# Performance work log

Measured on AMD Instinct MI355X. Metric: run time of the kernel, lower is better.

The kernel has to match this reference:

```python
import jax, jax.numpy as jnp
from jax import lax

D_MODEL = 4096
BATCH = 4
SEQ = 2048
DEPTH = 2
DEC_BATCH = 32
DEC_SEQ = 1

N_MIXERS = 2
WINDOW = 128
ATTN_HEAD_DIM = 64
N_Q_HEADS = D_MODEL // ATTN_HEAD_DIM
N_KV_HEADS = N_Q_HEADS // 8
Q_PER_KV = N_Q_HEADS // N_KV_HEADS
Q_DIM = N_Q_HEADS * ATTN_HEAD_DIM
KV_DIM = N_KV_HEADS * ATTN_HEAD_DIM
QKV_DIM = Q_DIM + 2 * KV_DIM
HGRN_EXPAND = 128
HGRN_HEADS = D_MODEL // HGRN_EXPAND
HGRN_KEY_DIM = HGRN_EXPAND
HGRN_VAL_DIM = D_MODEL // HGRN_HEADS
HGRN_CHUNK = 64
D_FF = -(-8 * D_MODEL // (3 * 256)) * 256
N_ATTN_LAYERS = (DEPTH + 1) // 2
N_HGRN_LAYERS = DEPTH // 2
RMS_EPS = 1e-5


def rmsnorm(x, w):
    xf = x.astype(jnp.float32)
    y = xf * lax.rsqrt(jnp.mean(xf * xf, axis=-1, keepdims=True) + RMS_EPS)
    return (y * w.astype(jnp.float32)).astype(x.dtype)


def sink_softmax_weights(s, sink):
    m = jnp.maximum(jnp.max(s, axis=-1, keepdims=True), sink)
    e = jnp.exp(s - m)
    den = jnp.sum(e, axis=-1, keepdims=True) + jnp.exp(sink - m)
    return e / den


def split_qkv(xn, w_qkv, b_qkv):
    B, L, _ = xn.shape
    qkv = xn @ w_qkv + b_qkv
    q = qkv[..., :Q_DIM].reshape(B, L, N_KV_HEADS, Q_PER_KV, ATTN_HEAD_DIM)
    k = qkv[..., Q_DIM:Q_DIM + KV_DIM].reshape(B, L, N_KV_HEADS, ATTN_HEAD_DIM)
    v = qkv[..., Q_DIM + KV_DIM:].reshape(B, L, N_KV_HEADS, ATTN_HEAD_DIM)
    return q, k, v


def swa_prompt(xn, w_qkv, b_qkv, sinks, w_o, b_o):
    B, S, _ = xn.shape
    NB = S // WINDOW
    q, k, v = split_qkv(xn, w_qkv, b_qkv)
    qb = q.reshape(B, NB, WINDOW, N_KV_HEADS, Q_PER_KV, ATTN_HEAD_DIM)
    kb = k.reshape(B, NB, WINDOW, N_KV_HEADS, ATTN_HEAD_DIM)
    vb = v.reshape(B, NB, WINDOW, N_KV_HEADS, ATTN_HEAD_DIM)
    zk = jnp.zeros_like(kb[:, :1])
    kk = jnp.concatenate([jnp.concatenate([zk, kb[:, :-1]], axis=1), kb], axis=2)
    vv = jnp.concatenate([jnp.concatenate([zk, vb[:, :-1]], axis=1), vb], axis=2)
    scale = ATTN_HEAD_DIM ** -0.5
    s = jnp.einsum('bnqhgd,bnkhd->bnhgqk', qb, kk, preferred_element_type=jnp.float32) * scale
    qi = jnp.arange(WINDOW)[:, None]
    kj = jnp.arange(2 * WINDOW)[None, :]
    diff = qi + WINDOW - kj
    band = (diff >= 0) & (diff < WINDOW)
    valid_key = (jnp.arange(NB)[:, None, None] > 0) | (kj >= WINDOW)[None]
    mask = band[None] & valid_key
    s = jnp.where(mask[None, :, None, None], s, -jnp.inf)
    sink = sinks.astype(jnp.float32).reshape(N_KV_HEADS, Q_PER_KV, 1, 1)
    p = sink_softmax_weights(s, sink)
    o = jnp.einsum('bnhgqk,bnkhd->bnqhgd', p, vv.astype(jnp.float32))
    o = o.reshape(B, S, Q_DIM).astype(xn.dtype)
    return o @ w_o + b_o, k[:, -WINDOW:], v[:, -WINDOW:]


def swa_sample(xn, ck, cv, w_qkv, b_qkv, sinks, w_o, b_o):
    B, L, _ = xn.shape
    q, k, v = split_qkv(xn, w_qkv, b_qkv)
    kk = jnp.concatenate([ck.astype(k.dtype), k], axis=1)
    vv = jnp.concatenate([cv.astype(v.dtype), v], axis=1)
    scale = ATTN_HEAD_DIM ** -0.5
    s = jnp.einsum('blhgd,bkhd->bhglk', q, kk, preferred_element_type=jnp.float32) * scale
    diff = (jnp.arange(L)[:, None] + WINDOW) - jnp.arange(WINDOW + L)[None, :]
    mask = (diff >= 0) & (diff < WINDOW)
    s = jnp.where(mask, s, -jnp.inf)
    sink = sinks.astype(jnp.float32).reshape(N_KV_HEADS, Q_PER_KV, 1, 1)
    p = sink_softmax_weights(s, sink)
    o = jnp.einsum('bhglk,bkhd->blhgd', p, vv.astype(jnp.float32))
    o = o.reshape(B, L, Q_DIM).astype(xn.dtype)
    return o @ w_o + b_o, kk[:, -WINDOW:], vv[:, -WINDOW:]


def gla_chunked(q, k, v, log_f, s0):
    B, L, H, K = q.shape
    V = v.shape[-1]
    C = HGRN_CHUNK if L % HGRN_CHUNK == 0 else L
    n = L // C

    def to_chunks(a):
        return a.reshape(B, n, C, H, a.shape[-1]).transpose(1, 0, 3, 2, 4)

    tri = jnp.tril(jnp.ones((C, C), dtype=bool))[:, :, None]

    def step(S, inp):
        qc, kc, vc, lc = inp
        b = jnp.cumsum(lc, axis=2)
        o_inter = jnp.einsum('bhck,bhkv->bhcv', qc * jnp.exp(b), S)
        diff = b[:, :, :, None, :] - b[:, :, None, :, :]
        decay = jnp.exp(jnp.where(tri, diff, -jnp.inf))
        A = jnp.einsum('bhtk,bhsk,bhtsk->bhts', qc, kc, decay)
        o_intra = jnp.einsum('bhts,bhsv->bhtv', A, vc)
        b_last = b[:, :, -1:, :]
        S_new = jnp.exp(b_last[:, :, 0, :])[..., None] * S + jnp.einsum(
            'bhck,bhcv->bhkv', kc * jnp.exp(b_last - b), vc)
        return S_new, o_inter + o_intra

    S_fin, o = lax.scan(step, s0, (to_chunks(q), to_chunks(k), to_chunks(v), to_chunks(log_f)))
    o = o.transpose(1, 0, 3, 2, 4).reshape(B, L, H, V)
    return o, S_fin


def hgrn2_mix(xn, s0, w_in, lb, norm_w, w_o):
    B, L, _ = xn.shape
    q, f, i, g = jnp.split(xn @ w_in, 4, axis=-1)
    q = jax.nn.silu(q.astype(jnp.float32)) * (HGRN_KEY_DIM ** -0.5)
    forget = lb + (1.0 - lb) * jax.nn.sigmoid(f.astype(jnp.float32))
    k = 1.0 - forget
    log_f = jnp.log(forget)
    hk = lambda a: a.reshape(B, L, HGRN_HEADS, HGRN_KEY_DIM)
    o, s_fin = gla_chunked(hk(q), hk(k), i.astype(jnp.float32).reshape(B, L, HGRN_HEADS, HGRN_VAL_DIM),
                           hk(log_f), s0.astype(jnp.float32))
    o = o * lax.rsqrt(jnp.mean(o * o, axis=-1, keepdims=True) + RMS_EPS) * norm_w.astype(jnp.float32)
    o = o.reshape(B, L, D_MODEL) * jax.nn.silu(g.astype(jnp.float32))
    return o.astype(xn.dtype) @ w_o, s_fin


def swiglu(xn, w_in, w_out):
    gate, up = jnp.split(xn @ w_in, 2, axis=-1)
    return (jax.nn.silu(gate) * up) @ w_out


def setup_inputs(seed: int = 0) -> dict:
    key = jax.random.key(seed)
    ks = jax.random.split(key, 24)
    nrm = lambda k, shape, sc: jax.random.normal(k, shape, jnp.float32) * sc
    D = D_MODEL
    return {
        "x_prompt": nrm(ks[0], (BATCH, SEQ, D), 1.0),
        "x_sample": nrm(ks[1], (DEC_BATCH, DEC_SEQ, D), 1.0),
        "cache_k": nrm(ks[2], (N_ATTN_LAYERS, DEC_BATCH, WINDOW, N_KV_HEADS, ATTN_HEAD_DIM), 1.0),
        "cache_v": nrm(ks[3], (N_ATTN_LAYERS, DEC_BATCH, WINDOW, N_KV_HEADS, ATTN_HEAD_DIM), 1.0),
        "state_hgrn": nrm(ks[4], (N_HGRN_LAYERS, DEC_BATCH, HGRN_HEADS, HGRN_KEY_DIM, HGRN_VAL_DIM), 0.3),
        "norm_mix": 1.0 + nrm(ks[5], (DEPTH, D), 0.02),
        "norm_ffn": 1.0 + nrm(ks[6], (DEPTH, D), 0.02),
        "norm_final": 1.0 + nrm(ks[7], (D,), 0.02),
        "attn_w_qkv": nrm(ks[8], (N_ATTN_LAYERS, D, QKV_DIM), D ** -0.5),
        "attn_b_qkv": nrm(ks[9], (N_ATTN_LAYERS, QKV_DIM), 0.02),
        "attn_sinks": nrm(ks[10], (N_ATTN_LAYERS, N_Q_HEADS), 0.5),
        "attn_w_o": nrm(ks[11], (N_ATTN_LAYERS, Q_DIM, D), Q_DIM ** -0.5),
        "attn_b_o": nrm(ks[12], (N_ATTN_LAYERS, D), 0.02),
        "hgrn_w_in": nrm(ks[13], (N_HGRN_LAYERS, D, 4 * D), D ** -0.5),
        "hgrn_lower_bounds": nrm(ks[14], (DEPTH, D), 0.1),
        "hgrn_norm": 1.0 + nrm(ks[15], (N_HGRN_LAYERS, HGRN_VAL_DIM), 0.02),
        "hgrn_w_o": nrm(ks[16], (N_HGRN_LAYERS, D, D), D ** -0.5),
        "ffn_w_in": nrm(ks[17], (DEPTH, D, 2 * D_FF), D ** -0.5),
        "ffn_w_out": nrm(ks[18], (DEPTH, D_FF, D), D_FF ** -0.5),
    }


def reference(x_prompt, x_sample, cache_k, cache_v, state_hgrn,
              norm_mix, norm_ffn, norm_final,
              attn_w_qkv, attn_b_qkv, attn_sinks, attn_w_o, attn_b_o,
              hgrn_w_in, hgrn_lower_bounds, hgrn_norm, hgrn_w_o,
              ffn_w_in, ffn_w_out):
    p_lb = jax.nn.softmax(hgrn_lower_bounds.astype(jnp.float32), axis=0)
    lower_bounds = jnp.cumsum(p_lb, axis=0) - p_lb[0:1]

    hp, hs = x_prompt, x_sample
    wk_p, wv_p, st_p, wk_s, wv_s, st_s = [], [], [], [], [], []
    for i in range(DEPTH):
        xp_n = rmsnorm(hp, norm_mix[i])
        xs_n = rmsnorm(hs, norm_mix[i])
        if i % N_MIXERS == 0:
            a = i // N_MIXERS
            mp, kp, vp = swa_prompt(xp_n, attn_w_qkv[a], attn_b_qkv[a], attn_sinks[a], attn_w_o[a], attn_b_o[a])
            ms, ks_, vs_ = swa_sample(xs_n, cache_k[a], cache_v[a], attn_w_qkv[a], attn_b_qkv[a],
                                      attn_sinks[a], attn_w_o[a], attn_b_o[a])
            wk_p.append(kp.astype(cache_k.dtype)); wv_p.append(vp.astype(cache_v.dtype))
            wk_s.append(ks_.astype(cache_k.dtype)); wv_s.append(vs_.astype(cache_v.dtype))
        else:
            r = i // N_MIXERS
            s0_p = jnp.zeros((hp.shape[0], HGRN_HEADS, HGRN_KEY_DIM, HGRN_VAL_DIM), jnp.float32)
            mp, sp = hgrn2_mix(xp_n, s0_p, hgrn_w_in[r], lower_bounds[i], hgrn_norm[r], hgrn_w_o[r])
            ms, ss = hgrn2_mix(xs_n, state_hgrn[r], hgrn_w_in[r], lower_bounds[i], hgrn_norm[r], hgrn_w_o[r])
            st_p.append(sp.astype(state_hgrn.dtype)); st_s.append(ss.astype(state_hgrn.dtype))
        hp = hp + mp
        hs = hs + ms
        hp = hp + swiglu(rmsnorm(hp, norm_ffn[i]), ffn_w_in[i], ffn_w_out[i])
        hs = hs + swiglu(rmsnorm(hs, norm_ffn[i]), ffn_w_in[i], ffn_w_out[i])

    y_prompt = rmsnorm(hp, norm_final)
    y_sample = rmsnorm(hs, norm_final)
    win_k_prompt = jnp.stack(wk_p)
    win_v_prompt = jnp.stack(wv_p)
    state_prompt = jnp.stack(st_p)
    win_k_sample = jnp.stack(wk_s)
    win_v_sample = jnp.stack(wv_s)
    state_sample = jnp.stack(st_s)
    return (y_prompt, y_sample, win_k_prompt, win_v_prompt, state_prompt, win_k_sample, win_v_sample, state_sample)
```

## Files before the change

### kernel.hip

```cpp
#include <hip/hip_runtime.h>
#include <cstdio>
#include <cstdint>
namespace pg8 {
#define PG8_LAS __attribute__((address_space(3)))
typedef unsigned short bf16_t;
typedef short bf16x8 __attribute__((ext_vector_type(8)));
typedef float f32x4 __attribute__((ext_vector_type(4)));
typedef unsigned u32x4 __attribute__((ext_vector_type(4)));
constexpr int BM = 256, BK = 64, HALF = 128, HTB = HALF * BK * 2  , STAGE_BYTES = 8 * HTB, NXCD = 8, WGM = 8;

__host__ __device__ __forceinline__ int lds_byte(int r, int c) { const int st = (r >> 4) * 2 + (c >> 5), rr = r & 15, cc = c & 31, ob = rr * 64 + cc * 2; return st * 1024 + (ob ^ (((ob >> 9) & 1) << 5)); }
__host__ __device__ __forceinline__ void stage_rc(int b, int& R, int& C) { const int st = b / 1024, sb = b % 1024, swz = sb ^ (((sb >> 9) & 1) << 5); R = (st >> 1) * 16 + swz / 64; C = (st & 1) * 32 + (swz % 64) / 2; }
__host__ __device__ __forceinline__ int perm32(int rho) { const int n = rho >> 4, i = rho & 15; return 8 * (i >> 2) + 4 * n + (i & 3); }

struct Unit { int pm, pn; };
struct Gemm { const bf16_t* A; const bf16_t* Bt; int M, N, K; };

struct StaticOrder {
    int nM, nN, nwg, G, c, nx;
    __host__ __device__ void init(int M, int N, int G_, int c_, int nx_ = NXCD) { nM = M / BM; nN = N / BM; nwg = nM * nN; G = G_; c = c_; nx = nx_; }
    __host__ __device__ bool next(int i, Unit& u) const {
        const long L = (long)i * G + c; if (L >= nwg) return false;
        int wgid = (int)L; { const int q = nwg / nx, r = nwg % nx, xcd = wgid % nx, off = wgid / nx; wgid = (xcd < r ? xcd * (q + 1) : r * (q + 1) + (xcd - r) * q) + off; }
        const int nig = WGM * nN, gid = wgid / nig, fm = gid * WGM, gsz = (nM - fm) < WGM ? (nM - fm) : WGM;
// ... 869 lines not shown
        GLA_LOAD(X, (c) + 3); GLA_GS(G, (c) + 2); \
    } while (0)
    GLA_LOAD(B, 0); GLA_STORE(B);
    GLA_LOAD(A, 1); GLA_LOAD(B, 2); GLA_GS(gsE, 0); GLA_GS(gsO, 1);
    for (int c = 0; c < 32; c += 2) {
        GLA_CHUNK(c, A, gsE);
        GLA_CHUNK(c + 1, B, gsO);
    }
#undef GLA_LOAD
#undef GLA_STORE
#undef GLA_GS
#undef GLA_CHUNK
    float* so = state_out + ((size_t)(b * 32 + hh) * 128 + kb * 32) * 128 + vb0 * 32 + l31;
#pragma unroll
    for (int r = 0; r < 16; ++r) { so[(size_t)crow(r, h) * 128] = S0[r]; so[(size_t)crow(r, h) * 128 + 32] = S1[r]; }
}
__device__ __forceinline__ void gla_sample_unit(LAS unsigned char* lds, const float* sraw, const float* st_in, const float* lb, const float* nw, bf16* OG, float* st_out, int sb, int hh, int tid, int wave, int lane) {
    LAS float* fk = (LAS float*)lds; LAS float* kk = fk + 128; LAS float* qv = kk + 128; LAS float* iv = qv + 128; LAS float* part = iv + 128; LAS float* red = part + 512;
    __syncthreads();
    const float* sr = sraw + (size_t)sb * NHG + hh * 128;
    if (tid < 128) { const float q = sr[tid], f = sr[D + tid], x = sr[2 * D + tid]; const float l = lb[hh * 128 + tid]; const float k1 = (1.0f - l) * fast_rcp(1.0f + __expf(f));
        fk[tid] = 1.0f - k1; kk[tid] = k1; qv[tid] = siluf_(q) * 0.08838834764831845f; iv[tid] = x; }
    __syncthreads();
    const int v = tid & 127, kg = tid >> 7; const size_t base = ((size_t)(sb * 32 + hh) * 128 + kg * 32) * 128 + v; const float xi = iv[v]; float op = 0.f;
    float s0v[32];
#pragma unroll
    for (int k = 0; k < 32; ++k) s0v[k] = __builtin_nontemporal_load(st_in + base + (size_t)k * 128);
#pragma unroll
    for (int k = 0; k < 32; ++k) { const float s = fk[kg * 32 + k] * s0v[k] + kk[kg * 32 + k] * xi; __builtin_nontemporal_store(s, st_out + base + (size_t)k * 128); op += qv[kg * 32 + k] * s; }
    part[kg * 128 + v] = op;
    __syncthreads();
    float o = 0.f;
    if (tid < 128) { o = (part[tid] + part[128 + tid]) + (part[256 + tid] + part[384 + tid]); const float ws = wave_sum(o * o); if (lane == 0) red[wave] = ws; }
    __syncthreads();
    if (tid < 128) { const float rstd = __builtin_amdgcn_rsqf((red[0] + red[1]) * (1.0f / 128.0f) + RMS_EPS); const float g = sr[3 * D + tid];
        OG[(size_t)(MP + sb) * D + hh * 128 + tid] = (bf16)(pk2(o * rstd * nw[tid] * siluf_(g), 0.f) & 0xffffu); }
}

struct Args { const float* in[19]; float* out; unsigned char* ws; int ph_lo, ph_hi, li, pad; };
enum { I_XP = 0, I_XS, I_CK, I_CV, I_ST, I_NMIX, I_NFFN, I_NFIN, I_WQKV, I_BQKV, I_SINK, I_WO, I_BO, I_HWIN, I_HLB, I_HNORM, I_HWO, I_FWIN, I_FWOUT };

template <class Epi, bool I8 = false> __device__ __forceinline__ void run_gemm(LAS unsigned char* lds, const bf16* A, const bf16* Bt, int N, int K, const Epi& E, int Gn = (int)gridDim.x, int cn = (int)blockIdx.x, int nx = pg8::NXCD) {
    pg8::Gemm g{A, Bt, MP, N, K}; pg8::StaticOrder S; S.init(MP, N, Gn, cn, nx);
    pg8::gemm_phase<Epi, pg8::StaticOrder, true, true, I8>(lds, g, S, E);
}
__device__ __forceinline__ void sample_deal(int nwg, int& u0, int& ustep) { const int G = (int)gridDim.x, first = nwg % G; if (first == 0) { u0 = (int)blockIdx.x; ustep = G; } else { u0 = (int)blockIdx.x >= first ? (int)blockIdx.x - first : (1 << 30); ustep = G - first; } }
__device__ __forceinline__ void sample_res(LAS unsigned char* lds, const bf16* A, int K, const bf16* Bt, bf16* xb, float* out, const float* bias, ssq_t* ss, int tid, int wave, int lane) {
    const int row = tid >> 4, n = tid & 15;
    SampleA sa; const bool resident = (K == D) && (int)blockIdx.x < D / 16; if (resident) sample_load_a(sa, A, wave, lane);
    for (int u = blockIdx.x; u < D / 16; u += gridDim.x) { float r[1];
        if (K == D) sgemm_unit_ra<1>(sa, Bt + (size_t)u * 16 * K, Bt + (size_t)u * 16 * K, (LAS float*)lds, wave, lane, tid, r); else sgemm_unit<1>(A, K, Bt + (size_t)u * 16 * K, Bt + (size_t)u * 16 * K, (LAS float*)lds, wave, lane, tid, r);
        const int col = u * 16 + n; const size_t off = (size_t)row * D + col; float x = bf2f(xb[off]) + r[0] + (bias ? bias[col] : 0.f);
        if (out) out[off] = x; else { const bf16 xr = (bf16)(pk2(x, 0.f) & 0xffffu); xb[off] = xr; x = bf2f(xr); }
        float sq = x * x; sq += __shfl_xor(sq, 1); sq += __shfl_xor(sq, 2); sq += __shfl_xor(sq, 4); sq += __shfl_xor(sq, 8);
        if (n == 0) __hip_atomic_fetch_add(ss + row, ss_fix(sq), RLX_AGENT); }
}
__device__ __forceinline__ void sample_res_ksplit(LAS unsigned char* lds, volatile LAS unsigned* flagw, const bf16* A, const bf16* Bt, bf16* xb, ssq_t* ss, float* part, unsigned* cnt, int tid, int wave, int lane) {
    constexpr int KC = DFF / 8, NST = KC / 32;
    static_assert(KC * 8 == DFF && NST * 32 == KC, "K-chunks of whole 32-k steps");
    const int bx = (int)blockIdx.x, kc = bx & 7, nb = bx >> 3, fr = lane & 15, fq = lane >> 4;
    constexpr int NFW = (2 * NST + NWAVES - 1) / NWAVES; v4u af[NFW];
#pragma unroll
    for (int i = 0; i < NFW; ++i) { const int f = wave + i * NWAVES, fc = f < 2 * NST ? f : 0, t = fc >> 1, h = fc & 1;
        af[i] = *(const v4u*)(A + (size_t)(16 * h + fr) * DFF + kc * KC + t * 32 + fq * 8); }
    const bf16* bp = Bt + (size_t)(nb * 128 + wave * 16 + fr) * DFF + kc * KC + fq * 8;
    bf16x8 b[NST];
#pragma unroll
    for (int t = 0; t < NST / 2; ++t) b[t] = *(const bf16x8*)(bp + t * 32);
#pragma unroll
    for (int i = 0; i < NFW; ++i) { const int f = wave + i * NWAVES; if (f < 2 * NST) *(LAS v4u*)(lds + f * 1024 + lane * 16) = af[i]; }
#pragma unroll
    for (int t = NST / 2; t < NST; ++t) b[t] = *(const bf16x8*)(bp + t * 32);
    __syncthreads();
    f32x4 c0 = (f32x4){0.f, 0.f, 0.f, 0.f}, c1 = (f32x4){0.f, 0.f, 0.f, 0.f};
#pragma unroll
    for (int t = 0; t < NST; ++t) { const bf16x8 a0 = *(const LAS bf16x8*)(lds + (2 * t) * 1024 + lane * 16), a1 = *(const LAS bf16x8*)(lds + (2 * t + 1) * 1024 + lane * 16);
        c0 = MFMA16(b[t], a0, c0); c1 = MFMA16(b[t], a1, c1); }
    { float* pp = part + ((size_t)kc * MS + fr) * D + nb * 128 + wave * 16 + 4 * fq; *(f32x4*)pp = c0; *(f32x4*)(pp + (size_t)16 * D) = c1; }
    asm volatile("s_waitcnt vmcnt(0)" ::: "memory");
    __syncthreads();
    if (tid == 0) { __builtin_amdgcn_fence(__ATOMIC_RELEASE, "agent"); asm volatile("s_waitcnt vmcnt(0)" ::: "memory");
        const unsigned old = xb_add(cnt + nb, 1u); unsigned last = 0u;
        if (old == 7u) { __builtin_amdgcn_fence(__ATOMIC_ACQUIRE, "agent"); asm volatile("s_waitcnt vmcnt(0)" ::: "memory"); last = 1u; }
        *flagw = last; }
    __syncthreads();
    if (*flagw) {
        const int row = tid >> 4, c8 = nb * 128 + (tid & 15) * 8; f32x4 s0 = (f32x4){0.f, 0.f, 0.f, 0.f}, s1 = s0;
#pragma unroll
        for (int k = 0; k < 8; ++k) { const float* pp = part + ((size_t)k * MS + row) * D + c8; s0 += *(const f32x4*)pp; s1 += *(const f32x4*)(pp + 4); }
        const v4u xr = *(const v4u*)(xb + (size_t)row * D + c8); const unsigned xw_[4] = {xr.x, xr.y, xr.z, xr.w}; float o[8];
#pragma unroll
        for (int e = 0; e < 8; ++e) { const float xv = __builtin_bit_cast(float, (e & 1) ? (xw_[e >> 1] & 0xffff0000u) : (xw_[e >> 1] << 16)); o[e] = xv + (e < 4 ? s0[e & 3] : s1[e & 3]); }
        v4u w; w.x = pk2(o[0], o[1]); w.y = pk2(o[2], o[3]); w.z = pk2(o[4], o[5]); w.w = pk2(o[6], o[7]); *(v4u*)(xb + (size_t)row * D + c8) = w;
        const unsigned ww_[4] = {w.x, w.y, w.z, w.w}; float sq = 0.f;
#pragma unroll
        for (int e = 0; e < 8; ++e) { const float xv = __builtin_bit_cast(float, (e & 1) ? (ww_[e >> 1] & 0xffff0000u) : (ww_[e >> 1] << 16)); sq += xv * xv; }
        sq += __shfl_xor(sq, 1); sq += __shfl_xor(sq, 2); sq += __shfl_xor(sq, 4); sq += __shfl_xor(sq, 8);
        if ((tid & 15) == 0) __hip_atomic_fetch_add(ss + row, ss_fix(sq), RLX_AGENT);
    }
    __syncthreads();
}
#ifndef FFI_IDLE_UNITS
#define FFI_IDLE_UNITS 5
#endif
__device__ __forceinline__ void sample_ffn_in(LAS unsigned char* lds, const bf16* A, const bf16* Bt, bf16* H, const ssq_t* ss, int tid, int wave, int lane) {
    const int row = tid >> 4, n = tid & 15;
    const int Gs = (int)gridDim.x, first = ((MP / 256) * (NFI / 256)) % Gs, nidle = first ? Gs - first : 0, nfast = nidle * FFI_IDLE_UNITS < DFF / 16 ? nidle * FFI_IDLE_UNITS : 0;
    int su0, sus, suend;
    if (nfast && (int)blockIdx.x >= first) { su0 = (int)blockIdx.x - first; sus = nidle; suend = nfast; } else if (nfast) { su0 = nfast + (int)blockIdx.x; sus = first; suend = DFF / 16; } else { su0 = (int)blockIdx.x; sus = Gs; suend = DFF / 16; }
    SampleA sa; if (su0 < suend) sample_load_a(sa, A, wave, lane);
    for (int u = su0; u < suend; u += sus) { const int j0 = u * 16; const bf16* bg = Bt + (size_t)(256 * (j0 >> 7) + (j0 & 127)) * D; float r[2];
        sgemm_unit_ra<2>(sa, bg, bg + (size_t)128 * D, (LAS float*)lds, wave, lane, tid, r);
        const float rs = ss_rstd(ss, row); H[(size_t)row * DFF + j0 + n] = (bf16)(pk2(siluf_(r[0] * rs) * (r[1] * rs), 0.f) & 0xffffu); }
}

__device__ __forceinline__ void sample_ffn_in_q(LAS unsigned char* lds, const signed char* A8, const signed char* Bq, bf16* H, const float* ra, const float* bs, int tid, int wave, int lane) {
    const int row = tid >> 4, n = tid & 15;
    const int Gs = (int)gridDim.x, first = ((MP / 256) * (NFI / 256)) % Gs, nidle = first ? Gs - first : 0, nfast = nidle * FFI_IDLE_UNITS < DFF / 16 ? nidle * FFI_IDLE_UNITS : 0;
    int su0, sus, suend;
    if (nfast && (int)blockIdx.x >= first) { su0 = (int)blockIdx.x - first; sus = nidle; suend = nfast; } else if (nfast) { su0 = nfast + (int)blockIdx.x; sus = first; suend = DFF / 16; } else { su0 = (int)blockIdx.x; sus = Gs; suend = DFF / 16; }
    SampleA8 sa; if (su0 < suend) sample_load_a8(sa, A8, wave, lane);
    const float rs = ra[row];
    for (int u = su0; u < suend; u += sus) { const int j0 = u * 16, wr0 = 256 * (j0 >> 7) + (j0 & 127); const signed char* bg = Bq + (size_t)wr0 * D; float r[2];
        sgemm_unit_i8x2(sa, bg, bg + (size_t)128 * D, (LAS float*)lds, wave, lane, tid, r);
        H[(size_t)row * DFF + j0 + n] = (bf16)(pk2(siluf_(r[0] * (rs * bs[wr0 + n])) * (r[1] * (rs * bs[wr0 + 128 + n])), 0.f) & 0xffffu); }
}

#define PTR64(k) ({ const unsigned long long v_ = ptab[k]; ((unsigned long long)(unsigned)__builtin_amdgcn_readfirstlane((int)(v_ >> 32)) << 32) | (unsigned)__builtin_amdgcn_readfirstlane((int)v_); })
#define PIN(k) ((const float*)(const GAS float*)PTR64(k))
constexpr int CI0 = (D / 64) * (QKVN / 32), CI1 = (D / 64) * (D / 32), CI2 = (D / 64) * (NFI / 32), CI3 = (DFF / 64) * (D / 32), CI4 = (D / 64) * (NHG / 32);
constexpr int CO_WO = CI0, CO_FI0 = CO_WO + CI1, CO_FO0 = CO_FI0 + CI2, CO_HI = CO_FO0 + CI3, CO_HO = CO_HI + CI4, CO_FI1 = CO_HO + CI1, CO_FO1 = CO_FI1 + CI2, CO_END = CO_FO1 + CI3;
__device__ __forceinline__ CvItem cv_lookup(volatile LAS unsigned long long* ptab, int it) {
    unsigned char* ws = (unsigned char*)(GAS unsigned char*)PTR64(20); CvItem c; int r = it;
    if (r < CO_WO)       { c.W = PIN(I_WQKV); c.K = D; c.N = QKVN; c.WT = (bf16*)(ws + WS_WQKV); c.map = 0; c.kw = PIN(I_NMIX); }
    else if (r < CO_FI0) { r -= CO_WO;  c.W = PIN(I_WO); c.K = D; c.N = D; c.WT = (bf16*)(ws + WS_WO); c.map = 0; c.kw = nullptr; }
    else if (r < CO_FO0) { r -= CO_FI0; c.W = PIN(I_FWIN); c.K = D; c.N = NFI; c.WT = (bf16*)(ws + WS_WFI0); c.map = 1; c.kw = PIN(I_NFFN); }
    else if (r < CO_HI)  { r -= CO_FO0; c.W = PIN(I_FWOUT); c.K = DFF; c.N = D; c.WT = (bf16*)(ws + WS_WFO0); c.map = 0; c.kw = nullptr; }
    else if (r < CO_HO)  { r -= CO_HI;  c.W = PIN(I_HWIN); c.K = D; c.N = NHG; c.WT = (bf16*)(ws + WS_WHI); c.map = 2; c.kw = PIN(I_NMIX) + D; }
    else if (r < CO_FI1) { r -= CO_HO;  c.W = PIN(I_HWO); c.K = D; c.N = D; c.WT = (bf16*)(ws + WS_WHO); c.map = 0; c.kw = nullptr; }
    else if (r < CO_FO1) { r -= CO_FI1; c.W = PIN(I_FWIN) + (size_t)D * NFI; c.K = D; c.N = NFI; c.WT = (bf16*)(ws + WS_WFI1); c.map = 1; c.kw = PIN(I_NFFN) + D; }
    else                 { r -= CO_FO1; c.W = PIN(I_FWOUT) + (size_t)DFF * D; c.K = DFF; c.N = D; c.WT = (bf16*)(ws + WS_WFO1); c.map = 0; c.kw = nullptr; }
    c.item = r; return c;
}
__device__ __forceinline__ void convert_items(volatile LAS unsigned long long* ptab, int lo, int hi, int worker, int nworkers, LAS float* scr, int lane) {
    for (int it = lo + worker; it < hi; it += 2 * nworkers) {
        const bool two = it + nworkers < hi;
        const CvItem ca = cv_lookup(ptab, it), cb = cv_lookup(ptab, two ? it + nworkers : it);
        float va[32], vb[32], ka, kb_;
        cv_load(ca, lane, va, ka);
        if (two) cv_load(cb, lane, vb, kb_);
        cv_store(ca, lane, va, ka, scr);
        if (two) cv_store(cb, lane, vb, kb_, scr);
    }
}
#ifndef CV_S7
#define CV_S7 8192
#endif
constexpr int S7_LO = CO_HO, S7_HI = CO_HO + CV_S7;
static_assert(S7_HI <= CO_FO1, "the P7 slot holds only weights that are first used after P7");
#ifndef CV_SPLIT
#define CV_SPLIT CO_WO
#endif
static_assert(CV_SPLIT >= CO_WO && (CV_SPLIT <= S7_LO || CV_SPLIT >= S7_HI), "P0 converts items [0, CV_SPLIT), P1's conversion half the rest");

__global__ void __launch_bounds__(NWAVES * 64, 2) fwd_kernel(Args args) {
    extern __shared__ __attribute__((aligned(16))) unsigned char lds_raw[];
    LAS unsigned char* lds = (LAS unsigned char*)lds_raw;
    volatile LAS unsigned* MISC = (volatile LAS unsigned*)(lds + MISC_OFF);
    const int tid = threadIdx.x, lane = tid & 63, wave = __builtin_amdgcn_readfirstlane(tid >> 6);
    const int G = gridDim.x; const int bx = blockIdx.x; const int vcu = (G % 8 == 0) ? (bx % 8) * (G / 8) + bx / 8 : bx;
    unsigned char* ws = args.ws;
    gu32* ctl = (gu32*)(ws + WS_CTL);
    for (int u = tid; u < (LDS_BYTES - LDSCTL_OFF) / 4; u += NWAVES * 64) ((LAS unsigned*)(lds + LDSCTL_OFF))[u] = 0u;
    __syncthreads();
    volatile LAS unsigned long long* ptab = (volatile LAS unsigned long long*)(lds + PTAB_OFF);
    if (tid == 0) {
#pragma unroll
        for (int k = 0; k < 19; ++k) ptab[k] = (unsigned long long)args.in[k];
        ptab[19] = (unsigned long long)args.out; ptab[20] = (unsigned long long)args.ws; }
    __syncthreads();
    XcdBarrier bar; bar.bar = (unsigned*)(ctl + CW_BAR); bar.x = 0; bar.st = nullptr;
    if (N_LAUNCHES == 1) bar = xcd_barrier_post((unsigned*)(ctl + CW_BAR), MISC + 8);
#define GRID_BAR() do { if (N_LAUNCHES == 1) xcd_barrier(bar); } while (0)
    const int lo = args.ph_lo, hi = args.ph_hi;
#ifdef ONLY_PHASE
#define IN(k) ((k) == ONLY_PHASE && lo <= (k) && (k) < hi)
#else
#define IN(k) (lo <= (k) && (k) < hi)
#endif
#define BOTH(k) (IN(k) && IN((k) + 1))
#ifndef REPMASK
#define REPMASK 0
#endif
#ifndef REPN
#define REPN 1
#endif
#define REPEAT(k) for (int rep_ = 0; rep_ < (((REPMASK) >> (k)) & 1) * (REPN) + 1; ++rep_)
#define WSB ((unsigned char*)(GAS unsigned char*)PTR64(20))
#define WQKV ((bf16*)(WSB + WS_WQKV))
#define WO ((bf16*)(WSB + WS_WO))
#define WFI0 ((bf16*)(WSB + WS_WFI0))
#define WFO0 ((bf16*)(WSB + WS_WFO0))
#define WHI ((bf16*)(WSB + WS_WHI))
#define WHO ((bf16*)(WSB + WS_WHO))
#define WFI1 ((bf16*)(WSB + WS_WFI1))
#define WFO1 ((bf16*)(WSB + WS_WFO1))
#define XB ((bf16*)(WSB + WS_XN))
#define Qb ((bf16*)(WSB + WS_Q))
#define Kb ((bf16*)(WSB + WS_K))
#define Vb ((bf16*)(WSB + WS_V))
#define Ob ((bf16*)(WSB + WS_O))
#define Hb ((bf16*)(WSB + WS_H))
#define QT ((bf16*)(WSB + WS_QT))
#define KT ((bf16*)(WSB + WS_KT))
#define KP ((bf16*)(WSB + WS_KP))
#define VI ((bf16*)(WSB + WS_VI))
#define GSb ((bf16*)(WSB + WS_GS))
#define DEC ((float*)(WSB + WS_DEC))
#define SRAW ((float*)(WSB + WS_SRAW))
#define LB ((float*)(WSB + WS_LB))
#define XQ ((signed char*)(WSB + WS_XQ))
#define XQS ((signed char*)(WSB + WS_RA + 65536))
#define RA ((float*)(WSB + WS_RA))
#define WQ1 ((signed char*)(WSB + WS_WQ1))
#define BSC ((float*)(WSB + WS_BSC))
#define WQ0 ((signed char*)(WSB + WS_WQ0))
#define WQO ((signed char*)(WSB + WS_WQO))
#define WQQ ((signed char*)(WSB + WS_WQQ))
#define BSCQ ((float*)(WSB + WS_BSCQ))
#define BSCO ((float*)(WSB + WS_BSCO))
#define BSC0 ((float*)(WSB + WS_BSC0))
#define SSB(k) ((ssq_t*)(WSB + WS_CTL + CW_SS * 4) + (k) * SS_STRIDE)
#define SS0 SSB(0)
#define SS1 SSB(1)
#define SS2 SSB(2)
#define SS3 SSB(3)
#define SS4 SSB(4)
#define out ((float*)(GAS float*)PTR64(19))

    if (IN(0)) REPEAT(0) {
        LAS float* scr = (LAS float*)(lds + RING_OFF + wave * 16384);
        const int gw = vcu * NWAVES + wave, NGW = G * NWAVES;
        convert_items(ptab, 0, CV_SPLIT < S7_LO ? CV_SPLIT : S7_LO, gw, NGW, scr, lane);
        if (CV_SPLIT > S7_HI) convert_items(ptab, S7_HI, CV_SPLIT, gw, NGW, scr, lane);
        for (int m = gw; m < MT; m += NGW) row_to_bf16_ss(m < MP ? PIN(I_XP) + (size_t)m * D : PIN(I_XS) + (size_t)(m - MP) * D, XB + (size_t)m * D, SS0 + m, lane, m < MP ? XQ + (size_t)m * D : nullptr, RA + (m < MP ? m : 0));
        if (bx == 0) for (int c = tid; c < D; c += NWAVES * 64) LB[c] = fast_rcp(1.0f + __expf(PIN(I_HLB)[c] - PIN(I_HLB)[D + c]));
        if (BOTH(0)) GRID_BAR();
    }
    if (IN(1)) REPEAT(1) {
        const int GH = G / 2; const bool gemm_side = (bx & 1) == 0; const int hidx = ((bx & 7) >> 1) + 4 * (bx >> 3);
        if (gemm_side) {
            unsigned* sideA = (unsigned*)(ctl + CW_SIDE_A); unsigned* tmo = (unsigned*)(ctl + CW_BAR) + XB_TMO;
            quant_rows_i8(hidx * NWAVES + wave, D, GH * NWAVES, lane, [&](int r, const bf16*& sp, signed char*& dp, float*& sc, float& ex) { sp = WQKV + (size_t)r * D; dp = WQQ + (size_t)r * D; sc = BSCQ + r; ex = 1.0f; });
            side_barrier(sideA, GH, tmo);
            { EpiQKVT<true> E{Qb, Kb, Vb, PIN(I_BQKV), out + OUT_WKP, out + OUT_WVP, SS0, RA, BSCQ, 0}; run_gemm<EpiQKVT<true>, true>(lds + RING_OFF, (const bf16*)XQ, (const bf16*)WQQ, D, D / 2, E, GH, hidx, 4); }
            { EpiQKVT<false> E{Qb, Kb, Vb, PIN(I_BQKV), out + OUT_WKP, out + OUT_WVP, SS0, nullptr, nullptr, 16}; run_gemm(lds + RING_OFF, XB, WQKV + (size_t)D * D, 2 * KVD, D, E, GH, hidx, 4); }
            const int row = tid >> 4, n = tid & 15;
            SampleA sa; if (hidx < QKVN / 16) sample_load_a(sa, XB + (size_t)MP * D, wave, lane);
            for (int u = hidx; u < QKVN / 16; u += GH) { float r[1]; sgemm_unit_ra<1>(sa, WQKV + (size_t)u * 16 * D, WQKV + (size_t)u * 16 * D, (LAS float*)lds, wave, lane, tid, r);
                const int col = u * 16 + n; const float v = r[0] * ss_rstd(SS0, MP + row) + PIN(I_BQKV)[col]; const bf16 vb = (bf16)(pk2(v, 0.f) & 0xffffu);
                if (col < D) Qb[(size_t)(MP + row) * D + col] = vb;
                else if (col < D + KVD) { Kb[(size_t)(MP + row) * KVD + col - D] = vb; out[OUT_WKS + ((size_t)row * 128 + 127) * KVD + col - D] = v; }
                else { Vb[(size_t)(MP + row) * KVD + col - D - KVD] = vb; out[OUT_WVS + ((size_t)row * 128 + 127) * KVD + col - D - KVD] = v; } }
            side_barrier(sideA, 2 * GH, tmo);
            { AttnKV kv; if (hidx < NBATCH * 16 * 8) attn_kv_load(kv, Kb, Vb, hidx >> 7, hidx & 7, (hidx >> 3) & 15, tid);
              for (int u = hidx; u < NBATCH * 16 * 8; u += GH) { const int hkv = u & 7, n = (u >> 3) & 15, b = u >> 7; const int un = u + GH; const bool hn = un < NBATCH * 16 * 8;
                  attn_prompt_unit(lds + RING_OFF, Qb, Kb, Vb, Ob, PIN(I_SINK), b, hkv, n, kv, hn, un >> 7, un & 7, (un >> 3) & 15, tid, wave, lane); } }
            for (int u = hidx; u < MS * 8; u += GH) attn_sample_unit(lds + RING_OFF, Qb, Kb, Vb, Ob, PIN(I_SINK), PIN(I_CK), PIN(I_CV), out + OUT_WKS, out + OUT_WVS, u >> 3, u & 7, tid, wave, lane);
            side_barrier(sideA, 3 * GH, tmo);
            quant_rows_i8(hidx * NWAVES + wave, MP, GH * NWAVES, lane, [&](int r, const bf16*& sp, signed char*& dp, float*& sc, float& ex) { sp = Ob + (size_t)r * D; dp = XQ + (size_t)r * D; sc = RA + r; ex = 1.0f; });
        } else {
            LAS float* scr = (LAS float*)(lds + RING_OFF + wave * 16384); const int wk = hidx * NWAVES + wave, nwk = (G - GH) * NWAVES;
            if (CV_SPLIT < S7_LO) convert_items(ptab, CV_SPLIT, S7_LO, wk, nwk, scr, lane);
            convert_items(ptab, CV_SPLIT > S7_HI ? CV_SPLIT : S7_HI, CO_END, wk, nwk, scr, lane);
        }
        if (BOTH(1)) GRID_BAR();
    }
    if (IN(2)) REPEAT(2) {
        quant_rows_i8(vcu * NWAVES + wave, NFI, G * NWAVES, lane, [&](int r, const bf16*& sp, signed char*& dp, float*& sc, float& ex) { sp = WFI0 + (size_t)r * D; dp = WQ0 + (size_t)r * D; sc = BSC0 + r; ex = 1.0f; });
        quant_rows_i8(vcu * NWAVES + wave, D, G * NWAVES, lane, [&](int r, const bf16*& sp, signed char*& dp, float*& sc, float& ex) { sp = WO + (size_t)r * D; dp = WQO + (size_t)r * D; sc = BSCO + r; ex = 1.0f; });
        __syncthreads();
        if (BOTH(2)) GRID_BAR();
    }
    if (IN(3)) {
        { EpiResT<true> E{XB, nullptr, PIN(I_BO), SS1, RA, BSCO}; run_gemm<EpiResT<true>, true>(lds + RING_OFF, (const bf16*)XQ, (const bf16*)WQO, D, D / 2, E); }
        sample_res(lds + RING_OFF, Ob + (size_t)MP * D, D, WO, XB + (size_t)MP * D, nullptr, PIN(I_BO), SS1 + MP, tid, wave, lane);
        if (BOTH(3)) GRID_BAR();
    }
    if (IN(4)) REPEAT(4) {
        quant_rows_i8(vcu * NWAVES + wave, MT, G * NWAVES, lane, [&](int r, const bf16*& sp, signed char*& dp, float*& sc, float& ex) { sp = XB + (size_t)r * D; dp = r < MP ? XQ + (size_t)r * D : XQS + (size_t)(r - MP) * D; sc = RA + r; ex = ss_rstd(SS1, r); });
        GRID_BAR();
        { EpiSwiGLUQ E{Hb, RA, BSC0}; run_gemm<EpiSwiGLUQ, true>(lds + RING_OFF, (const bf16*)XQ, (const bf16*)WQ0, NFI, D / 2, E); }
        sample_ffn_in_q(lds + RING_OFF, XQS, WQ0, Hb + (size_t)MP * DFF, RA + MP, BSC0, tid, wave, lane);
        if (BOTH(4)) GRID_BAR();
    }
    if (IN(5)) {
        { EpiRes E{XB, nullptr, nullptr, SS2}; run_gemm(lds + RING_OFF, Hb, WFO0, D, DFF, E); }
        if (G == 256) sample_res_ksplit(lds + RING_OFF, MISC + 12, Hb + (size_t)MP * DFF, WFO0, XB + (size_t)MP * D, SS2 + MP, (float*)(WSB + WS_PART), (unsigned*)(ctl + CW_SRES), tid, wave, lane);
        else sample_res(lds + RING_OFF, Hb + (size_t)MP * DFF, DFF, WFO0, XB + (size_t)MP * D, nullptr, nullptr, SS2 + MP, tid, wave, lane);
        if (BOTH(5)) GRID_BAR();
    }
    if (IN(6)) REPEAT(6) {
        { EpiHgrnIn E{QT, KT, VI, GSb, DEC, LB, SS2}; run_gemm(lds + RING_OFF, XB, WHI, NHG, D, E); }
        const int row = tid >> 4, n = tid & 15;
        SampleA sa; sample_load_a(sa, XB + (size_t)MP * D, wave, lane);
        for (int u = bx; u < NHG / 16; u += G) { float r[1]; sgemm_unit_ra<1>(sa, WHI + (size_t)u * 16 * D, WHI + (size_t)u * 16 * D, (LAS float*)lds, wave, lane, tid, r);
            const int R = u * 16, tile = R >> 8, w = R & 255; const int c0 = ((tile & 4) ? 2 * D : 0) + (w < 128 ? 0 : D) + (4 * (tile >> 3) + (tile & 3)) * 128 + (w & 127);
            const float rs = ss_rstd(SS2, MP + row); SRAW[(size_t)row * NHG + c0 + n] = r[0] * rs; }
        if (BOTH(6)) GRID_BAR();
    }
    if (IN(7)) REPEAT(7) {
        const int nseq = NBATCH * 32; const int half = G >= 2 * nseq ? nseq : 0;
        if (bx < nseq || half == 0) { for (int u = bx; u < nseq; u += (half ? nseq : G)) gla_prompt_seq(lds + RING_OFF, QT, KT, VI, GSb, DEC, PIN(I_HNORM), Ob, out + OUT_STP, u >> 5, u & 31, tid, wave, lane); }
        if (bx >= half) { for (int u = bx - half; u < MS * 32; u += G - half) gla_sample_unit(lds + RING_OFF, SRAW, PIN(I_ST), LB, PIN(I_HNORM), Ob, out + OUT_STS, u >> 5, u & 31, tid, wave, lane);
            if (half) { __syncthreads(); convert_items(ptab, S7_LO, S7_HI, (bx - half) * NWAVES + wave, (G - half) * NWAVES, (LAS float*)(lds + RING_OFF + wave * 16384), lane); }
            quant_rows_i8((bx - half) * NWAVES + wave, NFI, (G - half) * NWAVES, lane, [&](int r, const bf16*& sp, signed char*& dp, float*& sc, float& ex) { sp = WFI1 + (size_t)r * D; dp = WQ1 + (size_t)r * D; sc = BSC + r; ex = 1.0f; }); }
        __syncthreads();
        if (BOTH(7)) GRID_BAR();
    }
    if (IN(8)) {
        { EpiRes E{XB, nullptr, nullptr, SS3}; run_gemm(lds + RING_OFF, Ob, WHO, D, D, E); }
        sample_res(lds + RING_OFF, Ob + (size_t)MP * D, D, WHO, XB + (size_t)MP * D, nullptr, nullptr, SS3 + MP, tid, wave, lane);
        if (BOTH(8)) GRID_BAR();
    }
    if (IN(9)) REPEAT(9) {
        quant_rows_i8(vcu * NWAVES + wave, MT, G * NWAVES, lane, [&](int r, const bf16*& sp, signed char*& dp, float*& sc, float& ex) { sp = XB + (size_t)r * D; dp = r < MP ? XQ + (size_t)r * D : XQS + (size_t)(r - MP) * D; sc = RA + r; ex = ss_rstd(SS3, r); });
        GRID_BAR();
        { EpiSwiGLUQ E{Hb, RA, BSC}; run_gemm<EpiSwiGLUQ, true>(lds + RING_OFF, (const bf16*)XQ, (const bf16*)WQ1, NFI, D / 2, E); }
        sample_ffn_in_q(lds + RING_OFF, XQS, WQ1, Hb + (size_t)MP * DFF, RA + MP, BSC, tid, wave, lane);
        if (BOTH(9)) GRID_BAR();
    }
    if (IN(10)) {
        { EpiRes E{XB, nullptr, nullptr, SS4}; run_gemm(lds + RING_OFF, Hb, WFO1, D, DFF, E); }
        if (G == 256) sample_res_ksplit(lds + RING_OFF, MISC + 12, Hb + (size_t)MP * DFF, WFO1, XB + (size_t)MP * D, SS4 + MP, (float*)(WSB + WS_PART), (unsigned*)(ctl + CW_SRES) + 32, tid, wave, lane);
        else sample_res(lds + RING_OFF, Hb + (size_t)MP * DFF, DFF, WFO1, XB + (size_t)MP * D, nullptr, nullptr, SS4 + MP, tid, wave, lane);
        if (BOTH(10)) GRID_BAR();
    }
    if (IN(11)) {
        const float* nf = PIN(I_NFIN); const ssq_t* s3 = SS4;
        const size_t NPC = (size_t)MT * D / 8, stride = (size_t)G * NWAVES * 64; size_t i = (size_t)vcu * (NWAVES * 64) + tid;
        const int c8 = tid & 511; const f32x4 w0 = ((const f32x4*)nf)[2 * c8], w1 = ((const f32x4*)nf)[2 * c8 + 1];
        auto fin = [&](size_t ii, v4u x, float rs) {
            f32x4 y0, y1; y0[0] = __builtin_bit_cast(float, x.x << 16); y0[1] = __builtin_bit_cast(float, x.x & 0xffff0000u); y0[2] = __builtin_bit_cast(float, x.y << 16); y0[3] = __builtin_bit_cast(float, x.y & 0xffff0000u);
            y1[0] = __builtin_bit_cast(float, x.z << 16); y1[1] = __builtin_bit_cast(float, x.z & 0xffff0000u); y1[2] = __builtin_bit_cast(float, x.w << 16); y1[3] = __builtin_bit_cast(float, x.w & 0xffff0000u);
            __builtin_nontemporal_store(y0 * rs * w0, (GAS f32x4*)(out + OUT_Y) + 2 * ii); __builtin_nontemporal_store(y1 * rs * w1, (GAS f32x4*)(out + OUT_Y) + 2 * ii + 1); };
        for (; i + 3 * stride < NPC; i += 4 * stride) { v4u x[4]; float rs[4];
#pragma unroll
            for (int q = 0; q < 4; ++q) { const size_t ii = i + q * stride; x[q] = ((const v4u*)XB)[ii]; rs[q] = ss_rstd(s3, (int)(ii >> 9)); }
#pragma unroll
            for (int q = 0; q < 4; ++q) fin(i + q * stride, x[q], rs[q]); }
        for (; i < NPC; i += stride) fin(i, ((const v4u*)XB)[i], ss_rstd(s3, (int)(i >> 9)));
    }
#undef IN
#undef BOTH
#undef GRID_BAR
#undef out
#undef WSB
#undef XQ
#undef XQS
#undef RA
#undef WQ1
#undef BSC
#undef WQ0
#undef WQO
#undef WQQ
#undef BSCQ
#undef BSCO
#undef BSC0
#undef WQKV
#undef WO
#undef WFI0
#undef WFO0
#undef WHI
#undef WHO
#undef WFI1
#undef WFO1
#undef XB
#undef Qb
#undef Kb
#undef Vb
#undef Ob
#undef Hb
#undef QT
#undef KT
#undef KP
#undef VI
#undef GSb
#undef DEC
#undef SRAW
#undef LB
#undef SSB
#undef SS0
#undef SS1
#undef SS2
#undef SS3
#undef SS4
}

extern "C" void kernel_launch(void* const* d_in, const int* in_sizes, int n_in, void* d_out, int out_size, void* d_ws, size_t ws_size, hipStream_t stream) {
    static int grid = 0;
    if (grid == 0) {
        if (n_in != 19 || (size_t)out_size != OUT_END || ws_size < WS_END) { fprintf(stderr, "kernel_launch: unexpected shapes (n_in %d, out %d, ws %zu); nothing launched\n", n_in, out_size, ws_size); grid = -1; return; }
        int dev = 0, cus = 0, per_cu = 0;
        if (hipGetDevice(&dev) != hipSuccess || hipDeviceGetAttribute(&cus, hipDeviceAttributeMultiprocessorCount, dev) != hipSuccess) { grid = -1; return; }
        if (hipFuncSetAttribute((const void*)fwd_kernel, hipFuncAttributeMaxDynamicSharedMemorySize, LDS_BYTES) != hipSuccess) { fprintf(stderr, "kernel_launch: hipFuncSetAttribute failed\n"); grid = -1; return; }
        if (hipOccupancyMaxActiveBlocksPerMultiprocessor(&per_cu, (const void*)fwd_kernel, NWAVES * 64, LDS_BYTES) != hipSuccess || per_cu < 1) { fprintf(stderr, "kernel_launch: occupancy query says %d blocks per CU\n", per_cu); }
        (void)hipGetLastError();
        grid = cus;
    }
    if (grid < 0) return;
    if (hipMemsetAsync((char*)d_ws + WS_CTL, 0, CTL_ZERO_BYTES, stream) != hipSuccess) { fprintf(stderr, "kernel_launch: memset failed\n"); return; }
    Args a{};
    for (int i = 0; i < 19; ++i) a.in[i] = (const float*)d_in[i];
    a.out = (float*)d_out; a.ws = (unsigned char*)d_ws;
    for (int li = 0; li < N_LAUNCHES; ++li) {
        a.ph_lo = (N_LAUNCHES == 1) ? 0 : li; a.ph_hi = (N_LAUNCHES == 1) ? NPHASE : li + 1; a.li = li; a.pad = 0;
        hipLaunchKernelGGL(fwd_kernel, dim3(grid), dim3(NWAVES * 64), LDS_BYTES, stream, a);
        const hipError_t le = hipPeekAtLastError();
        if (le != hipSuccess) { fprintf(stderr, "kernel_launch: launch %d failed: %s\n", li, hipGetErrorName(le)); break; }
    }
#ifdef EXTRA_PHASES
    { const int extra[] = {EXTRA_PHASES}; for (int e : extra) { a.ph_lo = e; a.ph_hi = e + 1; a.li = 1; hipLaunchKernelGGL(fwd_kernel, dim3(grid), dim3(NWAVES * 64), LDS_BYTES, stream, a); } }
#endif
#ifdef EXTRA_PHASES
    { const int extra[] = {EXTRA_PHASES}; for (int e : extra) { a.ph_lo = e; a.ph_hi = e + 1; a.li = 1; hipLaunchKernelGGL(fwd_kernel, dim3(grid), dim3(NWAVES * 64), LDS_BYTES, stream, a); } }
#endif
}
```

Measured before the change: 4.710 ms.

## Prefetch next weight unit in HGRN sample projection; simplify final rmsnorm loop

Stage 6's sample-token HGRN input projection now holds the B weight fragments in registers and prefetches the next unit's weights while the current MFMA reduction runs. It also performs the cross-wave reduction in the ring LDS area, replacing the generic sgemm_unit_ra helper. This is meant to hide global-load latency on this small skinny GEMM. Separately, the final rmsnorm loop drops its 4-way unrolled batched loads and nontemporal stores for a plain strided loop, which may lose memory-level parallelism and pollute the cache.

Result: no change. 4.687 ms (-0.5%).

```diff
diff --git a/kernel.hip b/kernel.hip
--- a/kernel.hip
+++ b/kernel.hip
@@ -1195,11 +1195,38 @@
     }
     if (IN(6)) REPEAT(6) {
         { EpiHgrnIn E{QT, KT, VI, GSb, DEC, LB, SS2}; run_gemm(lds + RING_OFF, XB, WHI, NHG, D, E); }
-        const int row = tid >> 4, n = tid & 15;
-        SampleA sa; sample_load_a(sa, XB + (size_t)MP * D, wave, lane);
-        for (int u = bx; u < NHG / 16; u += G) { float r[1]; sgemm_unit_ra<1>(sa, WHI + (size_t)u * 16 * D, WHI + (size_t)u * 16 * D, (LAS float*)lds, wave, lane, tid, r);
-            const int R = u * 16, tile = R >> 8, w = R & 255; const int c0 = ((tile & 4) ? 2 * D : 0) + (w < 128 ? 0 : D) + (4 * (tile >> 3) + (tile & 3)) * 128 + (w & 127);
-            const float rs = ss_rstd(SS2, MP + row); SRAW[(size_t)row * NHG + c0 + n] = r[0] * rs; }
+        {
+            const int row = tid >> 4, n = tid & 15, fr = lane & 15, fq = lane >> 4; constexpr int NU = NHG / 16;
+            SampleA sa; sample_load_a(sa, XB + (size_t)MP * D, wave, lane);
+            const float rs = ss_rstd(SS2, MP + row); LAS float* red = (LAS float*)(lds + RING_OFF);
+            bf16x8 b[4][4]; int u = bx;
+            if (u < NU) { const bf16* bp = WHI + (size_t)u * 16 * D + (size_t)fr * D + fq * 32 + wave * 128;
+#pragma unroll
+                for (int s2 = 0; s2 < 4; ++s2)
+#pragma unroll
+                    for (int j2 = 0; j2 < 4; ++j2) b[s2][j2] = *(const bf16x8*)(bp + s2 * 1024 + 8 * j2); }
+            for (; u < NU; u += G) {
+                f32x4 c0 = (f32x4){0.f, 0.f, 0.f, 0.f}, c1 = c0;
+#pragma unroll
+                for (int s2 = 0; s2 < 4; ++s2)
+#pragma unroll
+                    for (int j2 = 0; j2 < 4; ++j2) { c0 = MFMA16(b[s2][j2], sa.a0[s2][j2], c0); c1 = MFMA16(b[s2][j2], sa.a1[s2][j2], c1); }
+                const int un = u + G;
+                if (un < NU) { const bf16* bp = WHI + (size_t)un * 16 * D + (size_t)fr * D + fq * 32 + wave * 128;
+#pragma unroll
+                    for (int s2 = 0; s2 < 4; ++s2)
+#pragma unroll
+                        for (int j2 = 0; j2 < 4; ++j2) b[s2][j2] = *(const bf16x8*)(bp + s2 * 1024 + 8 * j2); }
+                *(LAS f32x4*)(red + ((wave * 2 + 0) * 64 + lane) * 4) = c0; *(LAS f32x4*)(red + ((wave * 2 + 1) * 64 + lane) * 4) = c1;
+                LDS_BARRIER();
+                const int rb = row >> 4, lp = (n >> 2) * 16 + (row & 15), rg = n & 3; float r0 = 0.f;
+#pragma unroll
+                for (int w = 0; w < 8; ++w) r0 += red[((w * 2 + rb) * 64 + lp) * 4 + rg];
+                LDS_BARRIER();
+                const int R = u * 16, tile = R >> 8, w2 = R & 255; const int c0i = ((tile & 4) ? 2 * D : 0) + (w2 < 128 ? 0 : D) + (4 * (tile >> 3) + (tile & 3)) * 128 + (w2 & 127);
+                SRAW[(size_t)row * NHG + c0i + n] = r0 * rs; }
+            __syncthreads();
+        }
         if (BOTH(6)) GRID_BAR();
     }
     if (IN(7)) REPEAT(7) {
@@ -1231,18 +1258,11 @@
     }
     if (IN(11)) {
         const float* nf = PIN(I_NFIN); const ssq_t* s3 = SS4;
-        const size_t NPC = (size_t)MT * D / 8, stride = (size_t)G * NWAVES * 64; size_t i = (size_t)vcu * (NWAVES * 64) + tid;
-        const int c8 = tid & 511; const f32x4 w0 = ((const f32x4*)nf)[2 * c8], w1 = ((const f32x4*)nf)[2 * c8 + 1];
-        auto fin = [&](size_t ii, v4u x, float rs) {
+        for (size_t i = (size_t)vcu * (NWAVES * 64) + tid; i < (size_t)MT * D / 8; i += (size_t)G * NWAVES * 64) { const int row = (int)(i >> 9), c8 = (int)(i & 511);
+            const float rs = ss_rstd(s3, row); const v4u x = ((const v4u*)XB)[i]; const f32x4 w0 = ((const f32x4*)nf)[2 * c8], w1 = ((const f32x4*)nf)[2 * c8 + 1];
             f32x4 y0, y1; y0[0] = __builtin_bit_cast(float, x.x << 16); y0[1] = __builtin_bit_cast(float, x.x & 0xffff0000u); y0[2] = __builtin_bit_cast(float, x.y << 16); y0[3] = __builtin_bit_cast(float, x.y & 0xffff0000u);
             y1[0] = __builtin_bit_cast(float, x.z << 16); y1[1] = __builtin_bit_cast(float, x.z & 0xffff0000u); y1[2] = __builtin_bit_cast(float, x.w << 16); y1[3] = __builtin_bit_cast(float, x.w & 0xffff0000u);
-            __builtin_nontemporal_store(y0 * rs * w0, (GAS f32x4*)(out + OUT_Y) + 2 * ii); __builtin_nontemporal_store(y1 * rs * w1, (GAS f32x4*)(out + OUT_Y) + 2 * ii + 1); };
-        for (; i + 3 * stride < NPC; i += 4 * stride) { v4u x[4]; float rs[4];
-#pragma unroll
-            for (int q = 0; q < 4; ++q) { const size_t ii = i + q * stride; x[q] = ((const v4u*)XB)[ii]; rs[q] = ss_rstd(s3, (int)(ii >> 9)); }
-#pragma unroll
-            for (int q = 0; q < 4; ++q) fin(i + q * stride, x[q], rs[q]); }
-        for (; i < NPC; i += stride) fin(i, ((const v4u*)XB)[i], ss_rstd(s3, (int)(i >> 9)));
+            ((f32x4*)(out + OUT_Y))[2 * i] = y0 * rs * w0; ((f32x4*)(out + OUT_Y))[2 * i + 1] = y1 * rs * w1; }
     }
 #undef IN
 #undef BOTH
```
